# Optimization experiments

Hardware: AMD Instinct MI355X
Metric: run time of the kernel (lower is better)

## Reference

```python
"""Hybrid streaming-encoder block (1 layer): adaLN-conditioned sandwich-normed
single mixer sub-layer whose mixing width is split into two parallel head groups,
(A) gated linear attention (GLA, chunked, chunk-causal) and (B) multi-head latent
attention (DeepSeek-V3 MLA, low-rank q / kv with decoupled rotary key,
block-causal chunk mask). Both groups read the same normalised + modulated input
through ONE combined input projection, each branch is SiLU-gated (Mamba style),
and the concatenated head-group outputs go through ONE output projection.

Inputs:  x (BATCH, SEQ, D_MODEL) f32, c (BATCH, D_MODEL) f32,
         positions (BATCH, SEQ) int32 (absolute stream positions, for rotary)
Output:  (BATCH, SEQ, D_MODEL)
"""
import jax, jax.numpy as jnp
from jax import lax
import numpy as np

D_MODEL = 4096
BATCH = 1
SEQ = 8192
DEPTH = 1

CHUNK = 64
Q_BLOCK = 128

D_MIX = D_MODEL
GLA_WIDTH = D_MIX // 2
GLA_HEADS = 16
GLA_DV = GLA_WIDTH // GLA_HEADS
GLA_DK = GLA_DV // 2
GLA_GATE_RANK = 16
GLA_GATE_TAU = 16.0

MLA_WIDTH = D_MIX - GLA_WIDTH
MLA_HEADS = 16
MLA_DV = MLA_WIDTH // MLA_HEADS
MLA_DN = 128
MLA_DR = 64
MLA_Q_RANK = 1536
MLA_KV_RANK = 512
ROPE_THETA = 10000.0

IN_SPLITS = (
    GLA_HEADS * GLA_DK,
    GLA_HEADS * GLA_DK,
    GLA_WIDTH,
    GLA_GATE_RANK,
    GLA_WIDTH,
    MLA_Q_RANK,
    MLA_KV_RANK,
    MLA_DR,
    MLA_WIDTH,
)
IN_WIDTH = sum(IN_SPLITS)

EPS = 1e-6


def rms_norm(t, g):
    tf = t.astype(jnp.float32)
    y = tf * lax.rsqrt(jnp.mean(tf * tf, axis=-1, keepdims=True) + EPS)
    return (y * g.astype(jnp.float32)).astype(t.dtype)


def apply_rope(t, cos, sin):
    tf = t.astype(jnp.float32)
    t1, t2 = jnp.split(tf, 2, axis=-1)
    return jnp.concatenate([t1 * cos - t2 * sin, t2 * cos + t1 * sin], axis=-1).astype(t.dtype)


def gla_chunk_causal(q, k, v, log_a):
    """Chunked gated linear attention, chunk-causal.
    q, k, log_a: (B,S,H,DK); v: (B,S,H,DV). Every frame of chunk n reads the
    gated state at the end of chunk n:
      S_n = diag(prod_{r in n} a_r) S_{n-1} + sum_{s in n} (k_s * prod_{r>s, r in n} a_r)^T v_s
      o_t = q_t S_n.
    """
    B, S, H, DK = q.shape
    DV = v.shape[-1]
    N = S // CHUNK
    f32 = jnp.float32
    qc = q.reshape(B, N, CHUNK, H, DK).astype(f32)
    kc = k.reshape(B, N, CHUNK, H, DK).astype(f32)
    vc = v.reshape(B, N, CHUNK, H, DV).astype(f32)
    la = log_a.reshape(B, N, CHUNK, H, DK).astype(f32)
    lcum = jnp.cumsum(la, axis=2)
    ltot = lcum[:, :, -1]
    k_dec = kc * jnp.exp(ltot[:, :, None] - lcum)
    q_dec = qc * jnp.exp(ltot)[:, :, None]
    scores = jnp.einsum('bnchd,bnshd->bnhcs', qc, k_dec)
    o_intra = jnp.einsum('bnhcs,bnshv->bnchv', scores, vc)
    kv = jnp.einsum('bnshd,bnshv->bnhdv', k_dec, vc)

    def step(state, inp):
        decay, kv_n = inp
        return decay[..., None] * state + kv_n, state

    s0 = jnp.zeros((B, H, DK, DV), f32)
    _, s_before = lax.scan(step, s0, (jnp.exp(ltot).swapaxes(0, 1), kv.swapaxes(0, 1)))
    s_before = s_before.swapaxes(0, 1)
    o_inter = jnp.einsum('bnchd,bnhdv->bnchv', q_dec, s_before)
    return (o_intra + o_inter).reshape(B, S, H, DV).astype(v.dtype)


def mla_chunk_causal(q_nope, q_rope, k_nope, k_rope, v):
    """Softmax attention with decoupled rotary key, block-causal chunk mask,
    swept over query blocks of Q_BLOCK.
    q_nope, k_nope: (B,S,H,DN); q_rope: (B,S,H,DR); k_rope: (B,S,DR); v: (B,S,H,DV)
    """
    B, S, H, DN = q_nope.shape
    DR = q_rope.shape[-1]
    nb = S // Q_BLOCK
    scale = (DN + DR) ** -0.5
    key_chunk = jnp.arange(S) // CHUNK

    def block(args):
        qn, qr, i = args
        s = (jnp.einsum('bqhd,bkhd->bhqk', qn, k_nope)
             + jnp.einsum('bqhr,bkr->bhqk', qr, k_rope)).astype(jnp.float32) * scale
        q_chunk = (i * Q_BLOCK + jnp.arange(Q_BLOCK)) // CHUNK
        mask = key_chunk[None, :] <= q_chunk[:, None]
        s = jnp.where(mask[None, None], s, -jnp.inf)
        p = jax.nn.softmax(s, axis=-1).astype(v.dtype)
        return jnp.einsum('bhqk,bkhv->bqhv', p, v)

    qn_b = q_nope.reshape(B, nb, Q_BLOCK, H, DN).swapaxes(0, 1)
    qr_b = q_rope.reshape(B, nb, Q_BLOCK, H, DR).swapaxes(0, 1)
    out = lax.map(block, (qn_b, qr_b, jnp.arange(nb)))
    return out.swapaxes(0, 1).reshape(B, S, H, v.shape[-1])


def setup_inputs(seed: int = 0) -> dict:
    key = jax.random.key(seed)
    ks = jax.random.split(key, 20)
    f32 = jnp.float32
    nrm = lambda k, shape, s: jax.random.normal(k, shape, f32) * s
    x = nrm(ks[0], (BATCH, SEQ, D_MODEL), 1.0)
    c = nrm(ks[1], (BATCH, D_MODEL), 1.0)
    offset = jax.random.randint(ks[2], (BATCH, 1), 0, 4096, dtype=jnp.int32)
    positions = (offset + jnp.arange(SEQ, dtype=jnp.int32)[None, :]).astype(jnp.int32)
    w_ada = nrm(ks[3], (D_MODEL, 3 * D_MODEL), 0.5 * D_MODEL ** -0.5)
    b_ada = nrm(ks[4], (3 * D_MODEL,), 0.01)
    g_pre = 1.0 + nrm(ks[5], (D_MODEL,), 0.02)
    g_post = 1.0 + nrm(ks[6], (D_MODEL,), 0.02)
    w_in = nrm(ks[7], (D_MODEL, IN_WIDTH), D_MODEL ** -0.5)
    w_alpha_up = nrm(ks[8], (GLA_GATE_RANK, GLA_HEADS * GLA_DK), GLA_GATE_RANK ** -0.5)
    b_alpha = nrm(ks[9], (GLA_HEADS * GLA_DK,), 0.1)
    g_gla_out = 1.0 + nrm(ks[10], (GLA_DV,), 0.02)
    g_q_norm = 1.0 + nrm(ks[11], (MLA_Q_RANK,), 0.02)
    w_uq = nrm(ks[12], (MLA_Q_RANK, MLA_HEADS * (MLA_DN + MLA_DR)), MLA_Q_RANK ** -0.5)
    g_kv_norm = 1.0 + nrm(ks[13], (MLA_KV_RANK,), 0.02)
    w_ukv = nrm(ks[14], (MLA_KV_RANK, MLA_HEADS * (MLA_DN + MLA_DV)), MLA_KV_RANK ** -0.5)
    w_out = nrm(ks[15], (D_MIX, D_MODEL), D_MIX ** -0.5)
    return {"x": x, "c": c, "positions": positions, "w_ada": w_ada, "b_ada": b_ada,
            "g_pre": g_pre, "g_post": g_post, "w_in": w_in, "w_alpha_up": w_alpha_up,
            "b_alpha": b_alpha, "g_gla_out": g_gla_out, "g_q_norm": g_q_norm, "w_uq": w_uq,
            "g_kv_norm": g_kv_norm, "w_ukv": w_ukv, "w_out": w_out}


def reference(x, c, positions, w_ada, b_ada, g_pre, g_post, w_in, w_alpha_up, b_alpha,
              g_gla_out, g_q_norm, w_uq, g_kv_norm, w_ukv, w_out):
    B, S, D = x.shape
    half = MLA_DR // 2
    inv_freq = ROPE_THETA ** (-jnp.arange(half, dtype=jnp.float32) / half)
    ang = positions.astype(jnp.float32)[..., None] * inv_freq
    cos, sin = jnp.cos(ang), jnp.sin(ang)
    offsets = [int(o) for o in np.cumsum(IN_SPLITS)[:-1]]

    for _ in range(DEPTH):
        mod = jax.nn.silu(c) @ w_ada + b_ada
        shift, scale, gate = jnp.split(mod, 3, axis=-1)
        h = rms_norm(x, g_pre) * (1.0 + scale[:, None]) + shift[:, None]

        proj = h @ w_in
        (g_q, g_k, g_v, g_alr, g_gate,
         m_cq, m_ckv, m_kr, m_gate) = jnp.split(proj, offsets, axis=-1)

        q_a = g_q.reshape(B, S, GLA_HEADS, GLA_DK) * (GLA_DK ** -0.5)
        k_a = g_k.reshape(B, S, GLA_HEADS, GLA_DK)
        v_a = g_v.reshape(B, S, GLA_HEADS, GLA_DV)
        log_a = jax.nn.log_sigmoid((g_alr @ w_alpha_up + b_alpha).astype(jnp.float32)) / GLA_GATE_TAU
        log_a = log_a.reshape(B, S, GLA_HEADS, GLA_DK)
        o_a = gla_chunk_causal(q_a, k_a, v_a, log_a)
        o_a = rms_norm(o_a, g_gla_out).reshape(B, S, GLA_WIDTH) * jax.nn.silu(g_gate)

        q_b = (rms_norm(m_cq, g_q_norm) @ w_uq).reshape(B, S, MLA_HEADS, MLA_DN + MLA_DR)
        q_nope, q_rope = q_b[..., :MLA_DN], q_b[..., MLA_DN:]
        q_rope = apply_rope(q_rope, cos[:, :, None, :], sin[:, :, None, :])
        kv_b = (rms_norm(m_ckv, g_kv_norm) @ w_ukv).reshape(B, S, MLA_HEADS, MLA_DN + MLA_DV)
        k_nope, v_b = kv_b[..., :MLA_DN], kv_b[..., MLA_DN:]
        k_rope = apply_rope(m_kr, cos, sin)
        o_b = mla_chunk_causal(q_nope, q_rope, k_nope, k_rope, v_b)
        o_b = o_b.reshape(B, S, MLA_WIDTH) * jax.nn.silu(m_gate)

        mix = jnp.concatenate([o_a, o_b], axis=-1) @ w_out
        x = x + gate[:, None] * rms_norm(mix, g_post)
    return x
```

## Files before the change

### kernel.hip

```cpp
#include <hip/hip_runtime.h>
#include <cstdio>
#include <cstdint>

typedef unsigned short bf16_t;
typedef short bf16x8 __attribute__((ext_vector_type(8)));
typedef float f32x4 __attribute__((ext_vector_type(4)));
typedef float f32x2 __attribute__((ext_vector_type(2)));
typedef unsigned u32x4 __attribute__((ext_vector_type(4)));
typedef unsigned u32x2 __attribute__((ext_vector_type(2)));

constexpr int S = 8192, DM = 4096, NT = 512, NWAVES = 8;
constexpr int IN_WIDTH = 10320, NPROJ = 10240, NTHIN = 80;
constexpr int PC_GQ = 0, PC_GK = 1024, PC_GV = 2048, PC_GGATE = 4096, PC_MCQ = 6144, PC_MCKV = 7680, PC_MGATE = 8192;
constexpr int NQ = 3072, NKV = 4096, QRANK = 1536, KVRANK = 512;
constexpr int NCH = 128, GH = 16;
constexpr float EPS = 1e-6f;
constexpr float C2 = 0.07216878364870322f * 1.4426950408889634f;

constexpr size_t MiB = 1u << 20;
constexpr size_t WS_CTL = 0, CTL_ZERO_BYTES = 256 * 1024, WS_MODP = 1 * MiB, WS_ROPE = 2 * MiB, WS_SSQQ = 4 * MiB, WS_SSQKV = 5 * MiB, WS_SSQMIX = 6 * MiB, WS_DECAY = 8 * MiB, WS_THIN = 9 * MiB,
                 WS_KR = 12 * MiB, WS_WTALL = 16 * MiB, WS_WTUQ = 97 * MiB, WS_WTUKV = 106 * MiB, WS_WTOUT = 110 * MiB, WS_H = 142 * MiB, WS_PROJ = 206 * MiB,
                 WS_Q = 366 * MiB, WS_KV = 414 * MiB, WS_KVN = 478 * MiB, WS_SN = 542 * MiB, WS_MIXIN = 574 * MiB, WS_MIX = 142 * MiB  , WS_END = 638 * MiB;
constexpr int CW_BAR = 4096;

__device__ __forceinline__ float bf2f(bf16_t b) { return __uint_as_float((unsigned)b << 16); }
__device__ __forceinline__ unsigned f2bf(float f) { unsigned u = __float_as_uint(f); return (u + 0x7fffu + ((u >> 16) & 1u)) >> 16; }
__device__ __forceinline__ unsigned pk2(float lo, float hi) { return f2bf(lo) | (f2bf(hi) << 16); }
__device__ __forceinline__ float silu_f(float x) { return x / (1.f + __expf(-x)); }
__device__ __forceinline__ float wave_sum(float v) {
#pragma unroll
    for (int o = 1; o < 64; o <<= 1) v += __shfl_xor(v, o);
    return v;
}

namespace pg8 {
#define PG8_LAS __attribute__((address_space(3)))
constexpr int BM = 256, BK = 64, HALF = 128, HTB = HALF * BK * 2  , STAGE_BYTES = 8 * HTB, NXCD = 8, WGM = 8;

__host__ __device__ __forceinline__ int lds_byte(int r, int c) { const int st = (r >> 4) * 2 + (c >> 5), rr = r & 15, cc = c & 31, ob = rr * 64 + cc * 2; return st * 1024 + (ob ^ (((ob >> 9) & 1) << 5)); }
__host__ __device__ __forceinline__ void stage_rc(int b, int& R, int& C) { const int st = b / 1024, sb = b % 1024, swz = sb ^ (((sb >> 9) & 1) << 5); R = (st >> 1) * 16 + swz / 64; C = (st & 1) * 32 + (swz % 64) / 2; }
__host__ __device__ __forceinline__ int perm32(int rho) { const int n = rho >> 4, i = rho & 15; return 8 * (i >> 2) + 4 * n + (i & 3); }

struct Unit { int pm, pn; };
struct Gemm { const bf16_t* A; const bf16_t* Bt; int M, N, K, lda; };

struct StaticOrder {
    int nM, nN, nwg, G, c;
    __host__ __device__ void init(int M, int N, int G_, int c_) { nM = M / BM; nN = N / BM; nwg = nM * nN; G = G_; c = c_; }
    __host__ __device__ bool next(int i, Unit& u) const {
        const long L = (long)i * G + c; if (L >= nwg) return false;
        int wgid = (int)L; { const int q = nwg / NXCD, r = nwg % NXCD, xcd = wgid % NXCD, off = wgid / NXCD; wgid = (xcd < r ? xcd * (q + 1) : r * (q + 1) + (xcd - r) * q) + off; }
        const int nig = WGM * nN, gid = wgid / nig, fm = gid * WGM, gsz = (nM - fm) < WGM ? (nM - fm) : WGM;
        u.pm = fm + ((wgid % nig) % gsz); u.pn = (wgid % nig) / gsz; return true;
    }
    __device__ __forceinline__ void a_ready(const Unit&) const {}
    __device__ __forceinline__ void done(const Unit&) const {}
};

struct SplitOrderQ {
    int x, j, ok;
    __host__ __device__ void init(int v, int G) { x = v >> 5; j = v & 31; ok = (G == 256); }
    __host__ __device__ bool next(int i, Unit& u) const {
        if (!ok) return false;
        int idx; if (j < 16) { if (i > 1) return false; idx = 2 * j + i; } else { if (i > 0) return false; idx = 32 + (j - 16); }
        u.pm = 4 * x + idx / 12; u.pn = idx % 12; return true; }
    __device__ __forceinline__ void a_ready(const Unit&) const {}
    __device__ __forceinline__ void done(const Unit&) const {}
};
struct SplitOrderKV {
    int x, j, ok;
    __host__ __device__ void init(int v, int G) { x = v >> 5; j = v & 31; ok = (G == 256); }
    __host__ __device__ bool next(int i, Unit& u) const {
        if (!ok) return false;
        int idx; if (j < 16) { if (i > 0) return false; idx = j; } else { if (i > 2) return false; idx = 16 + 3 * (j - 16) + i; }
        u.pm = 4 * x + (idx >> 4); u.pn = idx & 15; return true; }
    __device__ __forceinline__ void a_ready(const Unit&) const {}
    __device__ __forceinline__ void done(const Unit&) const {}
};

typedef float f32x2_t __attribute__((ext_vector_type(2))); typedef __bf16 bf16x2_t __attribute__((ext_vector_type(2)));
__device__ __forceinline__ unsigned cvt_pk_bf16(float lo, float hi) { f32x2_t v = {lo, hi}; bf16x2_t b = __builtin_convertvector(v, bf16x2_t); return __builtin_bit_cast(unsigned, b); }
__device__ __forceinline__ u32x4 pack8v(f32x4 v0, f32x4 v1) { u32x4 w; w.x = cvt_pk_bf16(v0[0], v0[1]); w.y = cvt_pk_bf16(v0[2], v0[3]); w.z = cvt_pk_bf16(v1[0], v1[1]); w.w = cvt_pk_bf16(v1[2], v1[3]); return w; }
__device__ __forceinline__ float sumsq8(f32x4 a, f32x4 b) { return (a[0] * a[0] + a[1] * a[1]) + (a[2] * a[2] + a[3] * a[3]) + (b[0] * b[0] + b[1] * b[1]) + (b[2] * b[2] + b[3] * b[3]); }

struct EpiProjF {
    static constexpr bool PERM = true, AFTER_DRAIN = false;
    bf16_t* O; float* SSQQ; float* SSQKV;
    __device__ __forceinline__ void operator()(const f32x4 (&acc)[2][2][4][2], const Unit& u, int wr, int wc, int fr, int fq) const {
        const int row0 = u.pm * BM + wr * 64 + fr, col0 = u.pn * BM + wc * 32 + 8 * fq;
        const bool sq = u.pn >= 24 && u.pn < 32;
#pragma unroll
        for (int ai = 0; ai < 2; ++ai)
#pragma unroll
            for (int m = 0; m < 4; ++m) { const int row = row0 + ai * HALF + m * 16; bf16_t* rowp = O + (size_t)row * NPROJ + col0;
#pragma unroll
                for (int bj = 0; bj < 2; ++bj) *(u32x4*)(rowp + bj * HALF) = pack8v(acc[ai][bj][m][0], acc[ai][bj][m][1]);
                if (sq) { float s = sumsq8(acc[ai][0][m][0], acc[ai][0][m][1]) + sumsq8(acc[ai][1][m][0], acc[ai][1][m][1]);
                    s += __shfl_xor(s, 16); s += __shfl_xor(s, 32);
                    if (fq == 0) { if (u.pn < 30) SSQQ[(size_t)row * 24 + (u.pn - 24) * 4 + wc] = s; else SSQKV[(size_t)row * 8 + (u.pn - 30) * 4 + wc] = s; } } }
    }
};
struct EpiQF {
    static constexpr bool PERM = true, AFTER_DRAIN = false;
    bf16_t* O; const float* SSQQ; const f32x2* ROPE;
    __device__ __forceinline__ void operator()(const f32x4 (&acc)[2][2][4][2], const Unit& u, int wr, int wc, int fr, int fq) const {
        const int row0 = u.pm * BM + wr * 64 + fr, col0 = u.pn * BM + wc * 32 + 8 * fq;
        const bool rope = u.pn >= 8;
#pragma unroll
        for (int ai = 0; ai < 2; ++ai)
#pragma unroll
            for (int m = 0; m < 4; ++m) { const int row = row0 + ai * HALF + m * 16;
                const f32x4* sp = (const f32x4*)(SSQQ + (size_t)row * 24); f32x4 t = sp[0];
#pragma unroll
                for (int i = 1; i < 6; ++i) t = t + sp[i];
                const float r = C2 / sqrtf(((t[0] + t[1]) + (t[2] + t[3])) * (1.f / QRANK) + EPS);
                bf16_t* rowp = O + (size_t)row * NQ + col0;
#pragma unroll
                for (int bj = 0; bj < 2; ++bj) { f32x4 v0 = acc[ai][bj][m][0] * r, v1 = acc[ai][bj][m][1] * r;
                    if (rope) { const int i0 = ((col0 + bj * HALF) & 63) >> 1; const f32x4* cp = (const f32x4*)(ROPE + (size_t)row * 32 + i0); const f32x4 c01 = cp[0], c23 = cp[1];
                        const f32x4 w0 = {v0[0] * c01[0] - v0[1] * c01[1], v0[1] * c01[0] + v0[0] * c01[1], v0[2] * c01[2] - v0[3] * c01[3], v0[3] * c01[2] + v0[2] * c01[3]};
                        const f32x4 w1 = {v1[0] * c23[0] - v1[1] * c23[1], v1[1] * c23[0] + v1[0] * c23[1], v1[2] * c23[2] - v1[3] * c23[3], v1[3] * c23[2] + v1[2] * c23[3]};
                        v0 = w0; v1 = w1; }
                    *(u32x4*)(rowp + bj * HALF) = pack8v(v0, v1); } }
    }
};
struct EpiKVF {
    static constexpr bool PERM = true, AFTER_DRAIN = false;
    bf16_t* O; const float* SSQKV;
    __device__ __forceinline__ void operator()(const f32x4 (&acc)[2][2][4][2], const Unit& u, int wr, int wc, int fr, int fq) const {
        const int row0 = u.pm * BM + wr * 64 + fr, col0 = u.pn * BM + wc * 32 + 8 * fq;
#pragma unroll
        for (int ai = 0; ai < 2; ++ai)
#pragma unroll
            for (int m = 0; m < 4; ++m) { const int row = row0 + ai * HALF + m * 16;
                const f32x4* sp = (const f32x4*)(SSQKV + (size_t)row * 8); const f32x4 t = sp[0] + sp[1];
                const float r = 1.0f / sqrtf(((t[0] + t[1]) + (t[2] + t[3])) * (1.f / KVRANK) + EPS);
                bf16_t* rowp = O + (size_t)row * NKV + col0;
#pragma unroll
                for (int bj = 0; bj < 2; ++bj) *(u32x4*)(rowp + bj * HALF) = pack8v(acc[ai][bj][m][0] * r, acc[ai][bj][m][1] * r); }
    }
};
struct EpiMixF {
    static constexpr bool PERM = true, AFTER_DRAIN = false;
    bf16_t* O; float* SSQMIX;
    __device__ __forceinline__ void operator()(const f32x4 (&acc)[2][2][4][2], const Unit& u, int wr, int wc, int fr, int fq) const {
        const int row0 = u.pm * BM + wr * 64 + fr, col0 = u.pn * BM + wc * 32 + 8 * fq;
#pragma unroll
        for (int ai = 0; ai < 2; ++ai)
#pragma unroll
// ... 591 lines not shown
    ATT_STG_INIT();
    ATT_QLOAD(h, qb * QB);
    ATT_SLOAD(h, 0); ATT_VMW(); ATT_SWRITE_K(0);
    __syncthreads();
}
__device__ __forceinline__ void block(const Tensors& T, int h, int qb, int hn, int qbn, char* lds, Seam& S) {
    int tid = threadIdx.x; asm volatile("" : "+v"(tid));
    const int wid = __builtin_amdgcn_readfirstlane(tid >> 6), lane = tid & 63, r32 = lane & 31, hi = lane >> 5;
    const int NT = 4 * qb + 4, nact = 4 * qb + (wid >> 1) + 1;
    char* V_lds = lds; char* K_lds = lds + LDS_K;
    float* ws = (float*)(lds + LDS_WS) + wid * 64; float* li_l = ws, * al_l = ws + 32;
    float m_reg = -1e30f, l_reg = 0; f32x16 o[4] = {};
    ATT_STG_INIT();
    const int vb0 = (int)(uintptr_t)V_lds + v_rd_base(lane);
#define RESC(a) do { if (__any((a) < 1.f)) { if (hi == 0) al_l[r32] = (a); asm volatile("s_waitcnt lgkmcnt(0)" ::: "memory");              \
                     _Pragma("unroll") for (int d_ = 0; d_ < 4; ++d_) _Pragma("unroll") for (int r = 0; r < 16; ++r) o[d_][r] *= al_l[crow(r, hi)]; } } while (0)
#define ACT(t) ((t) < nact)
    f32x16 pA0, pA1, pB0, pB1; float alA, alB; bf16x8 pa0, pa1, pa2, pa3;
    char* qlds = lds + LDS_QR + wid * 4096 + lane * 16;
#pragma unroll
    for (int d0 = 0; d0 < 4; ++d0) *reinterpret_cast<bf16x8*>(qlds + d0 * 1024) = S.qr[8 + d0];
    ATT_SWRITE_V(0); SBAR();
    ATT_SLOAD(h, KVBLK);
    SBAR(); qkt<0>(pA0, pA1, K_lds, r32, hi, S.qr, qlds);
    partialSM(pA0, pA1, m_reg, alA, ACT(0));
    ATT_VMW(); ATT_SWRITE_V(1); ATT_SWRITE_K(1);
    __syncthreads();
#define HALF_STEP(PX0, PX1, alX, PY0, PY1, alY, t, KB, VB, SB) do {                                                      \
        SBAR(); if ((t) + 1 < NT) { ATT_SLOAD(h, ((t) + 1) * KVBLK); SBAR(); }                                           \
        qkt_fsm<KB>(PX0, PX1, K_lds, r32, hi, S.qr, qlds, PY0, PY1, alY, l_reg, pa0, pa1, pa2, pa3); SBAR();             \
        pv_tile<VB>(o, vb0, pa0, pa1, pa2, pa3); partialSM(PX0, PX1, m_reg, alX, ACT(t));                          \
        __syncthreads();                                                                                                  \
        if ((t) + 1 < NT) { ATT_VMW(); ATT_SWRITE_V(SB); ATT_SWRITE_K(SB); }                                             \
        RESC(alX); __syncthreads(); } while (0)
    for (int t = 1; t + 1 < NT; t += 2) {
        HALF_STEP(pB0, pB1, alB, pA0, pA1, alA, t, 1, 0, 0);
        HALF_STEP(pA0, pA1, alA, pB0, pB1, alB, t + 1, 0, 1, 1);
    }
    SBAR(); qkt<1>(pB0, pB1, K_lds, r32, hi, S.qr, qlds); SBAR();
    ATT_QLOAD_N(hn, qbn * QB); SBAR();
    finishSM(pA0, pA1, alA, l_reg, pa0, pa1, pa2, pa3); SBAR();
    pv_tile<0>(o, vb0, pa0, pa1, pa2, pa3);
    partialSM(pB0, pB1, m_reg, alB, ACT(NT - 1)); __syncthreads(); RESC(alB);
    ATT_SLOAD(hn, 0); ATT_QLOAD_R(hn, qbn * QB); SBAR();
    finishSM(pB0, pB1, alB, l_reg, pa0, pa1, pa2, pa3); SBAR(); pv_tile<1>(o, vb0, pa0, pa1, pa2, pa3);
    SBAR(); ATT_VMWN(4); ATT_SWRITE_K(0); SBAR();
    if (hi == 0) li_l[r32] = l_reg; asm volatile("s_waitcnt lgkmcnt(0)" ::: "memory");
    float rli[16];
#pragma unroll
    for (int r = 0; r < 16; ++r) rli[r] = __builtin_amdgcn_rcpf(li_l[crow(r, hi)]);
    const size_t rowb = (size_t)qb * QB + wid * QBLK;
#pragma unroll
    for (int r = 0; r < 16; ++r) { const size_t row = rowb + crow(r, hi);
        const bf16_t* gp = T.PROJ + row * NPROJ + PC_MGATE + h * 128 + r32; bf16_t* op = T.MIXIN + row * DM + 2048 + h * 128 + r32;
#pragma unroll
        for (int d0 = 0; d0 < 4; ++d0) { const float g = bf2f(__builtin_nontemporal_load(gp + d0 * 32)); const float v = o[d0][r] * rli[r] * (g * __builtin_amdgcn_rcpf(1.f + __builtin_amdgcn_exp2f(-1.4426950408889634f * g)));
            const float vn = __shfl_xor(v, 1);
            if ((r32 & 1) == 0) *(unsigned*)(op + d0 * 32) = cvtpk(v, vn); } }
    __syncthreads();
#undef RESC
#undef ACT
#undef HALF_STEP
}
__device__ __forceinline__ void phase(const Tensors& T, char* lds, int vcu, int G) {
    Seam S;
    const int nitems = GH * 16;
    int it = vcu; if (it >= nitems) return;
    int h = it >> 4, s = it & 15, pass = 0;
    prime(T, h, s, lds, S);
    for (;;) {
        const int qb = pass ? 31 - s : s;
        int hn = h, sn = s, passn = pass + 1, itn = it;
        const bool more_pass = pass == 0, more_item = it + G < nitems, last = !more_pass && !more_item;
        if (!more_pass) { passn = 0; itn = more_item ? it + G : it; hn = itn >> 4; sn = itn & 15; }
        const int qbn = last ? qb : (passn ? 31 - sn : sn);
        block(T, h, qb, last ? h : hn, qbn, lds, S);
        if (last) break;
        h = hn; s = sn; pass = passn; it = itn;
    }
}
#undef ATT_KOFF
#undef ATT_VMW
#undef ATT_OPQ
#undef ATT_VMWN
#undef ATT_SLOAD
#undef ATT_STG_INIT
#undef ATT_SWRITE_K
#undef ATT_SWRITE_V
#undef ATT_QLOAD
#undef ATT_QLOAD_N
#undef ATT_QLOAD_R
#undef SBAR
}


namespace glaf {
typedef float f32x16 __attribute__((ext_vector_type(16)));
__device__ __forceinline__ int crow(int r, int hi) { return (r & 3) + 8 * (r >> 2) + 4 * hi; }
typedef float f32x2_t __attribute__((ext_vector_type(2))); typedef __bf16 bf16x2_t __attribute__((ext_vector_type(2)));
__device__ __forceinline__ unsigned cvtpk(float lo, float hi) { f32x2_t v = {lo, hi}; bf16x2_t b = __builtin_convertvector(v, bf16x2_t); return __builtin_bit_cast(unsigned, b); }
__device__ __forceinline__ float log_sigmoid_f(float z) { const float t = __builtin_amdgcn_exp2f(-1.4426950408889634f * fabsf(z)); return fminf(z, 0.f) - 0.6931471805599453f * __builtin_amdgcn_logf(1.f + t); }
__device__ __forceinline__ float exp_f(float v) { return __builtin_amdgcn_exp2f(1.4426950408889634f * v); }
__device__ __forceinline__ float silu_fast(float x) { return x * __builtin_amdgcn_rcpf(1.f + __builtin_amdgcn_exp2f(-1.4426950408889634f * x)); }
template <int CTRL> __device__ __forceinline__ float dpp_add(float v) { return v + __builtin_bit_cast(float, __builtin_amdgcn_update_dpp(0, __builtin_bit_cast(int, v), CTRL, 0xf, 0xf, false)); }
__device__ __forceinline__ float row32_sum(float v) {
    v = dpp_add<0xB1>(v);
    v = dpp_add<0x4E>(v);
    v = dpp_add<0x141>(v);
    v = dpp_add<0x140>(v);
    return v + __shfl_xor(v, 16);
}
__device__ __forceinline__ int v_st(int k, int c) { const int kk = (k & ~0xC) | ((k & 4) << 1) | ((k & 8) >> 1); return ((kk >> 3) * 4 + (c >> 5)) * 512 + ((kk & 7) * 32 + (c & 31)) * 2; }
__device__ __forceinline__ int v_rd_base(int lane) { return ((lane & 3) << 3) | (((lane >> 2) & 3) << 6) | (((lane >> 4) & 1) << 5) | (((lane >> 5) & 1) << 8); }
typedef short s16x4 __attribute__((ext_vector_type(4)));
__device__ __forceinline__ void gla1(const bf16_t* __restrict__ PROJ, const float* __restrict__ THIN, const float* __restrict__ w_up, const float* __restrict__ b_alpha,
                                     bf16_t* __restrict__ KVNb, float* __restrict__ DECAY, float* ldsf, int vcu, int G) {
    int tid = threadIdx.x; asm volatile("" : "+v"(tid));
    const int wave = __builtin_amdgcn_readfirstlane(tid >> 6), lane = tid & 63, r32 = lane & 31, hi = lane >> 5;
    char* wb = (char*)ldsf + wave * 16384;
    float* wl = (float*)(wb + 8192);
    const int vb0 = (int)(uintptr_t)wb + v_rd_base(lane);
    for (int item = vcu * NWAVES + wave; item < NCH * GH; item += G * NWAVES) {
        const int n = item >> 4, h = item & 15, row0 = n * 64;
        bf16x8 kreg[8], vreg[16]; f32x4 treg[4];
#pragma unroll
        for (int i = 0; i < 8; ++i) { const int id = lane + 64 * i; kreg[i] = __builtin_nontemporal_load((const bf16x8*)(PROJ + (size_t)(row0 + (id >> 3)) * NPROJ + PC_GK + h * 64 + (id & 7) * 8)); }
#pragma unroll
        for (int i = 0; i < 4; ++i) { const int id = lane + 64 * i; const float* tp = THIN + (size_t)(row0 + (id >> 2)) * NTHIN + (id & 3) * 4;
            treg[i] = (*(const f32x4*)tp + *(const f32x4*)(tp + (size_t)S * NTHIN)) + (*(const f32x4*)(tp + 2 * (size_t)S * NTHIN) + *(const f32x4*)(tp + 3 * (size_t)S * NTHIN)); }
        float w[16];
#pragma unroll
        for (int r = 0; r < 16; ++r) w[r] = w_up[r * 1024 + h * 64 + lane];
        const float bias = b_alpha[h * 64 + lane];
#pragma unroll
        for (int i = 0; i < 16; ++i) { const int id = lane + 64 * i; vreg[i] = __builtin_nontemporal_load((const bf16x8*)(PROJ + (size_t)(row0 + (id >> 4)) * NPROJ + PC_GV + h * 128 + (id & 15) * 8)); }
#pragma unroll
        for (int i = 0; i < 8; ++i) *(bf16x8*)(wb + (lane + 64 * i) * 16) = kreg[i];
#pragma unroll
        for (int i = 0; i < 4; ++i) *(f32x4*)(wl + (lane + 64 * i) * 4) = treg[i];
        asm volatile("s_waitcnt lgkmcnt(0)" ::: "memory");
        float lc[64]; float cum = 0.f;
#pragma unroll
        for (int f = 0; f < 64; ++f) { float z = bias;
#pragma unroll
            for (int q = 0; q < 4; ++q) { const f32x4 a = *(const f32x4*)(wl + f * 16 + q * 4); z += a[0] * w[4 * q] + a[1] * w[4 * q + 1] + a[2] * w[4 * q + 2] + a[3] * w[4 * q + 3]; }
            cum += log_sigmoid_f(z) * (1.f / 16.f); lc[f] = cum; }
        DECAY[(size_t)item * 64 + lane] = exp_f(cum);
        const bf16_t* kl = (const bf16_t*)wb + lane;
        unsigned pk[32];
#pragma unroll
        for (int i = 0; i < 32; ++i) { const float k0 = bf2f(kl[(2 * i) * 64]) * exp_f(cum - lc[2 * i]), k1 = bf2f(kl[(2 * i + 1) * 64]) * exp_f(cum - lc[2 * i + 1]); pk[i] = cvtpk(k0, k1); }
        u32x4 fa0[4], fa1[4];
#pragma unroll
        for (int s = 0; s < 4; ++s)
#pragma unroll
            for (int i = 0; i < 4; ++i) { auto rr = __builtin_amdgcn_permlane32_swap(pk[8 * s + i], pk[8 * s + 4 + i], false, false); fa0[s][i] = rr[0]; fa1[s][i] = rr[1]; }
        asm volatile("s_waitcnt lgkmcnt(0)" ::: "memory");
#pragma unroll
        for (int i = 0; i < 16; ++i) { const int id = lane + 64 * i; *(bf16x8*)(wb + v_st(id >> 4, (id & 15) * 8)) = vreg[i]; }
        asm volatile("s_waitcnt lgkmcnt(0)" ::: "memory");
        bf16_t* op = KVNb + (size_t)item * 8192;
#define G1_TR(dst, off) asm volatile("ds_read_b64_tr_b16 %0, %1 offset:%2" : "=&v"(dst) : "v"(vb0), "i"(off) : "memory")
#define G1_B(b) do { s16x4 l0, l1, l2, l3, h0, h1, h2, h3; constexpr int b_ = (b) * 512;                                                   \
            G1_TR(l0, b_); G1_TR(h0, b_ + 2048); G1_TR(l1, b_ + 4096); G1_TR(h1, b_ + 6144); G1_TR(l2, b_ + 8192); G1_TR(h2, b_ + 10240); G1_TR(l3, b_ + 12288); G1_TR(h3, b_ + 14336); \
            asm volatile("s_waitcnt lgkmcnt(0)" ::: "memory"); __builtin_amdgcn_sched_barrier(0);                                         \
            const bf16x8 v0 = {l0[0], l0[1], l0[2], l0[3], h0[0], h0[1], h0[2], h0[3]}, v1 = {l1[0], l1[1], l1[2], l1[3], h1[0], h1[1], h1[2], h1[3]};     \
            const bf16x8 v2 = {l2[0], l2[1], l2[2], l2[3], h2[0], h2[1], h2[2], h2[3]}, v3 = {l3[0], l3[1], l3[2], l3[3], h3[0], h3[1], h3[2], h3[3]};     \
            f32x16 a0 = {}, a1 = {};                                                                                                         \
            a0 = __builtin_amdgcn_mfma_f32_32x32x16_bf16(__builtin_bit_cast(bf16x8, fa0[0]), v0, a0, 0, 0, 0); a1 = __builtin_amdgcn_mfma_f32_32x32x16_bf16(__builtin_bit_cast(bf16x8, fa1[0]), v0, a1, 0, 0, 0); \
            a0 = __builtin_amdgcn_mfma_f32_32x32x16_bf16(__builtin_bit_cast(bf16x8, fa0[1]), v1, a0, 0, 0, 0); a1 = __builtin_amdgcn_mfma_f32_32x32x16_bf16(__builtin_bit_cast(bf16x8, fa1[1]), v1, a1, 0, 0, 0); \
            a0 = __builtin_amdgcn_mfma_f32_32x32x16_bf16(__builtin_bit_cast(bf16x8, fa0[2]), v2, a0, 0, 0, 0); a1 = __builtin_amdgcn_mfma_f32_32x32x16_bf16(__builtin_bit_cast(bf16x8, fa1[2]), v2, a1, 0, 0, 0); \
            a0 = __builtin_amdgcn_mfma_f32_32x32x16_bf16(__builtin_bit_cast(bf16x8, fa0[3]), v3, a0, 0, 0, 0); a1 = __builtin_amdgcn_mfma_f32_32x32x16_bf16(__builtin_bit_cast(bf16x8, fa1[3]), v3, a1, 0, 0, 0); \
            bf16_t* orow = op + (32 * (b) + r32) * 64 + 4 * hi;                                       \
            _Pragma("unroll") for (int g_ = 0; g_ < 4; ++g_) {                                                                              \
                u32x2 w0, w1; w0.x = cvtpk(a0[4 * g_], a0[4 * g_ + 1]); w0.y = cvtpk(a0[4 * g_ + 2], a0[4 * g_ + 3]); w1.x = cvtpk(a1[4 * g_], a1[4 * g_ + 1]); w1.y = cvtpk(a1[4 * g_ + 2], a1[4 * g_ + 3]); \
                *(u32x2*)(orow + 8 * g_) = w0; *(u32x2*)(orow + 32 + 8 * g_) = w1; } } while (0)
        G1_B(0); G1_B(1); G1_B(2); G1_B(3);
#undef G1_B
#undef G1_TR
        asm volatile("s_waitcnt lgkmcnt(0)" ::: "memory");
    }
}
__device__ __forceinline__ void gla2(const bf16_t* __restrict__ KVNb, const float* __restrict__ DECAY, bf16_t* __restrict__ SN, int vcu, int G) {
    for (int e = vcu * NT + threadIdx.x; e < GH * 128 * 64; e += G * NT) {
        const int h = e / 8192, dk = e & 63;
        float st = 0.f;
#pragma unroll 16
        for (int n = 0; n < NCH; ++n) { const size_t off = (size_t)n * (GH * 8192) + e; st = DECAY[(size_t)(n * GH + h) * 64 + dk] * st + bf2f(__builtin_nontemporal_load(KVNb + off)); SN[off] = (bf16_t)f2bf(st); }
    }
}
__device__ __forceinline__ void gla3(const bf16_t* __restrict__ PROJ, const bf16_t* __restrict__ SN, const float* __restrict__ g_gla, bf16_t* __restrict__ MIXIN, float* ldsf, int vcu, int G) {
    int tid = threadIdx.x; asm volatile("" : "+v"(tid));
    const int wave = __builtin_amdgcn_readfirstlane(tid >> 6), lane = tid & 63, r32 = lane & 31, hi = lane >> 5;
    char* wb = (char*)ldsf + wave * 16384;
    for (int item = vcu * NWAVES + wave; item < NCH * GH; item += G * NWAVES) {
        const int n = item >> 4, h = item & 15, row0 = n * 64;
        bf16x8 qa[2][4], sb0[4], sb1[4]; float gl[4];
        const bf16_t* sp = SN + ((size_t)item * 128 + r32) * 64 + 8 * hi;
        { bf16x8 greg[16];
#pragma unroll
          for (int i = 0; i < 16; ++i) { const int id = lane + 64 * i; greg[i] = __builtin_nontemporal_load((const bf16x8*)(PROJ + (size_t)(row0 + (id >> 4)) * NPROJ + PC_GGATE + h * 128 + (id & 15) * 8)); }
#pragma unroll
          for (int b = 0; b < 4; ++b) gl[b] = g_gla[32 * b + r32];
#pragma unroll
          for (int fb = 0; fb < 2; ++fb)
#pragma unroll
            for (int s = 0; s < 4; ++s) qa[fb][s] = __builtin_nontemporal_load((const bf16x8*)(PROJ + (size_t)(row0 + 32 * fb + r32) * NPROJ + PC_GQ + h * 64 + 16 * s + 8 * hi));
#pragma unroll
          for (int s = 0; s < 4; ++s) sb0[s] = __builtin_nontemporal_load((const bf16x8*)(sp + 16 * s));
#pragma unroll
          for (int i = 0; i < 16; ++i) *(bf16x8*)(wb + (lane + 64 * i) * 16) = greg[i]; }
        __builtin_amdgcn_sched_barrier(0);
        f32x16 acc[2][4];
#define G3_MM(b, SB) do { _Pragma("unroll") for (int fb = 0; fb < 2; ++fb) { f32x16 a = {};                                                  \
            _Pragma("unroll") for (int s = 0; s < 4; ++s) a = __builtin_amdgcn_mfma_f32_32x32x16_bf16(qa[fb][s], SB[s], a, 0, 0, 0); acc[fb][b] = a; } } while (0)
#define G3_LD(b, SB) do { _Pragma("unroll") for (int s = 0; s < 4; ++s) SB[s] = __builtin_nontemporal_load((const bf16x8*)(sp + (size_t)(32 * (b)) * 64 + 16 * s)); } while (0)
        G3_LD(1, sb1); G3_MM(0, sb0); __builtin_amdgcn_sched_barrier(0);
        G3_LD(2, sb0); G3_MM(1, sb1); __builtin_amdgcn_sched_barrier(0);
        G3_LD(3, sb1); G3_MM(2, sb0); __builtin_amdgcn_sched_barrier(0);
        G3_MM(3, sb1);
#undef G3_MM
#undef G3_LD
        asm volatile("s_waitcnt lgkmcnt(0)" ::: "memory");
#pragma unroll
        for (int fb = 0; fb < 2; ++fb)
#pragma unroll
            for (int r = 0; r < 16; ++r) {
                float ss = (acc[fb][0][r] * acc[fb][0][r] + acc[fb][1][r] * acc[fb][1][r]) + (acc[fb][2][r] * acc[fb][2][r] + acc[fb][3][r] * acc[fb][3][r]);
                ss = row32_sum(ss);
                const float rstd = __builtin_amdgcn_rsqf(ss * (1.f / 128.f) + EPS);
                bf16_t* gp = (bf16_t*)(wb + (32 * fb + crow(r, hi)) * 256) + r32;
#pragma unroll
                for (int b = 0; b < 4; ++b) { const float g = bf2f(gp[32 * b]); const float v = acc[fb][b][r] * rstd * gl[b] * silu_fast(g);
                    gp[32 * b] = (bf16_t)cvtpk(v, 0.f); } }
        asm volatile("s_waitcnt lgkmcnt(0)" ::: "memory");
#pragma unroll
        for (int i = 0; i < 16; ++i) { const int id = lane + 64 * i; *(u32x4*)(MIXIN + (size_t)(row0 + (id >> 4)) * DM + h * 128 + (id & 15) * 8) = *(const u32x4*)(wb + id * 16); }
        asm volatile("s_waitcnt lgkmcnt(0)" ::: "memory");
    }
}
}


struct Args { const void* in[16]; float* out; unsigned char* ws; int ph_lo, ph_hi; };
__global__ void __launch_bounds__(NWAVES * 64, 2) mega_fwd(Args args) {
    extern __shared__ __attribute__((aligned(16))) unsigned char lds[];
    LAS unsigned char* ldsl = (LAS unsigned char*)lds;
    float* ldsf = (float*)lds;
    const int tid = threadIdx.x;
    const int G = gridDim.x; const int bx = blockIdx.x; const int vcu = (G % 8 == 0) ? (bx % 8) * (G / 8) + bx / 8 : bx;
    unsigned char* ws = args.ws;
    const float* x = (const float*)args.in[0]; const float* c = (const float*)args.in[1]; const int* pos = (const int*)args.in[2];
    const float* w_ada = (const float*)args.in[3]; const float* b_ada = (const float*)args.in[4]; const float* g_pre = (const float*)args.in[5]; const float* g_post = (const float*)args.in[6];
    const float* w_in = (const float*)args.in[7]; const float* w_up = (const float*)args.in[8]; const float* b_alpha = (const float*)args.in[9]; const float* g_gla = (const float*)args.in[10];
    const float* g_qn = (const float*)args.in[11]; const float* w_uq = (const float*)args.in[12]; const float* g_kvn = (const float*)args.in[13]; const float* w_ukv = (const float*)args.in[14]; const float* w_out = (const float*)args.in[15];
    float* out = args.out;
    float* MODP = (float*)(ws + WS_MODP); f32x2* ROPE = (f32x2*)(ws + WS_ROPE); float* SSQQ = (float*)(ws + WS_SSQQ); float* SSQKV = (float*)(ws + WS_SSQKV); float* SSQMIX = (float*)(ws + WS_SSQMIX);
    float* DECAY = (float*)(ws + WS_DECAY); float* THIN = (float*)(ws + WS_MIXIN)  ; bf16_t* KR = (bf16_t*)(ws + WS_KR);
    bf16_t* WTALL = (bf16_t*)(ws + WS_WTALL); bf16_t* WTUQ = (bf16_t*)(ws + WS_WTUQ); bf16_t* WTUKV = (bf16_t*)(ws + WS_WTUKV); bf16_t* WTOUT = (bf16_t*)(ws + WS_WTOUT);
    bf16_t* H = (bf16_t*)(ws + WS_H); bf16_t* PROJ = (bf16_t*)(ws + WS_PROJ); bf16_t* Q = (bf16_t*)(ws + WS_Q); bf16_t* KV = (bf16_t*)(ws + WS_KV);
    float* KVN = (float*)(ws + WS_KVN); bf16_t* SN = (bf16_t*)(ws + WS_SN); bf16_t* MIXIN = (bf16_t*)(ws + WS_MIXIN); float* MIX = (float*)(ws + WS_MIX);

    for (int u = tid; u < (LDS_BYTES - LDSCTL_OFF) / 4; u += NWAVES * 64) ((LAS unsigned*)(ldsl + LDSCTL_OFF))[u] = 0u;
    __syncthreads();
    const int lo = args.ph_lo, hi = args.ph_hi;
    unsigned* barw = (unsigned*)(ws + WS_CTL) + CW_BAR + lo * XCD_BAR_WORDS;
    XcdBarrier bar; bar.bar = barw; bar.x = 0; bar.st = nullptr;
    if (hi - lo > 1) bar = xcd_barrier_post(barw, (volatile LAS unsigned*)(ldsl + MISC_OFF) + 8);
#ifndef PH_MASK
#define PH_MASK 0xFF
#endif
#define IN(k) (((PH_MASK >> (k)) & 1) && lo <= (k) && (k) < hi)
#define GRID_BAR(k) do { if (IN(k) && IN((k) + 1)) xcd_barrier(bar); } while (0)
#ifndef REPEAT_MASK
#define REPEAT_MASK 0
#endif
#define REP(b) for (int rep_ = 0; rep_ < 1 + ((REPEAT_MASK >> (b)) & 1); ++rep_)

    if (IN(0)) REP(0) { const P0Args a{w_in, w_uq, w_ukv, w_out, g_qn, g_kvn, c, w_ada, pos, WTALL, WTUQ, WTUKV, WTOUT, MODP, ROPE}; p0_prologue(a, ldsf, vcu, G); }
    GRID_BAR(0);
    if (IN(1)) REP(1) p1_hnorm(x, g_pre, MODP, b_ada, H, ldsf, vcu, G);
    GRID_BAR(1);
    if (IN(2)) REP(2) {
        pg8::Gemm g{H, WTALL, S, NPROJ, DM, DM}; pg8::StaticOrder So; So.init(S, NPROJ, G, bx);
        pg8::EpiProjF E{PROJ, SSQQ, SSQKV};
        pg8::gemm_phase<pg8::EpiProjF, pg8::StaticOrder, true, true>(ldsl, g, So, E);
        thin_gemm(H, WTALL + (size_t)NPROJ * DM, THIN, ldsf, vcu, G);
#ifdef PROBE_THIN2
        for (int r_ = 0; r_ < PROBE_THIN2; ++r_) thin_gemm(H, WTALL + (size_t)NPROJ * DM, THIN, ldsf, vcu, G);
#endif
    }
    GRID_BAR(2);
    if (IN(3)) {
        if (G == 256) {
            REP(3) { pg8::Gemm g{PROJ + PC_MCQ, WTUQ, S, NQ, QRANK, NPROJ}; pg8::SplitOrderQ So; So.init(vcu, G);
              pg8::EpiQF E{Q, SSQQ, ROPE};
              pg8::gemm_phase<pg8::EpiQF, pg8::SplitOrderQ, true, true>(ldsl, g, So, E); }
            REP(3) { pg8::Gemm g{PROJ + PC_MCKV, WTUKV, S, NKV, KVRANK, NPROJ}; pg8::SplitOrderKV So; So.init(vcu, G);
              pg8::EpiKVF E{KV, SSQKV};
              pg8::gemm_phase<pg8::EpiKVF, pg8::SplitOrderKV, true, true>(ldsl, g, So, E); }
        } else {
            { pg8::Gemm g{PROJ + PC_MCQ, WTUQ, S, NQ, QRANK, NPROJ}; pg8::StaticOrder So; So.init(S, NQ, G, bx);
              pg8::EpiQF E{Q, SSQQ, ROPE};
              pg8::gemm_phase<pg8::EpiQF, pg8::StaticOrder, true, true>(ldsl, g, So, E); }
            { pg8::Gemm g{PROJ + PC_MCKV, WTUKV, S, NKV, KVRANK, NPROJ}; pg8::StaticOrder So; So.init(S, NKV, G, bx);
              pg8::EpiKVF E{KV, SSQKV};
              pg8::gemm_phase<pg8::EpiKVF, pg8::StaticOrder, true, true>(ldsl, g, So, E); }
        }
        REP(4) p3_krope(THIN, ROPE, KR, vcu, G);
        REP(4) glaf::gla1(PROJ, THIN, w_up, b_alpha, (bf16_t*)KVN, DECAY, ldsf, vcu, G);
    }
    GRID_BAR(3);
    if (IN(4)) {
        REP(6) glaf::gla2((const bf16_t*)KVN, DECAY, SN, vcu, G);
        REP(5) { const att::Tensors T{Q, KV, KR, PROJ, MIXIN}; att::phase(T, (char*)lds, vcu, G); }
    }
    GRID_BAR(4);
    if (IN(5)) REP(7) glaf::gla3(PROJ, SN, g_gla, MIXIN, ldsf, vcu, G);
    GRID_BAR(5);
    if (IN(6)) REP(8) {
        pg8::Gemm g{MIXIN, WTOUT, S, DM, DM, DM}; pg8::StaticOrder So; So.init(S, DM, G, bx);
        pg8::EpiMixF E{(bf16_t*)MIX, SSQMIX};
        pg8::gemm_phase<pg8::EpiMixF, pg8::StaticOrder, true, true>(ldsl, g, So, E);
    }
    GRID_BAR(6);
    if (IN(7)) { REP(9) p7_final(x, (const bf16_t*)MIX, SSQMIX, g_post, MODP, b_ada, out, ldsf, vcu, G);
        if (hi - lo > 1 && xb_ld(&barw[XB_TMO]) != 0u) { for (int m = vcu * NWAVES + (tid >> 6); m < S; m += G * NWAVES) if ((tid & 63) == 0) out[(size_t)m * DM] = __builtin_nanf(""); } }
#undef IN
#undef GRID_BAR
}


extern "C" void kernel_launch(void* const* d_in, const int* in_sizes, int n_in, void* d_out, int out_size, void* d_ws, size_t ws_size, hipStream_t stream) {
    static int grid = 0;
    if (grid == 0) {
        if (n_in != 16 || in_sizes[0] != S * DM || out_size != S * DM || ws_size < WS_END) { fprintf(stderr, "kernel_launch: unexpected shapes (n_in %d, in0 %d, out %d, ws %zu)\n", n_in, n_in > 0 ? in_sizes[0] : -1, out_size, ws_size); grid = -1; return; }
        int dev = 0, cus = 0, per_cu = 0;
        if (hipGetDevice(&dev) != hipSuccess || hipDeviceGetAttribute(&cus, hipDeviceAttributeMultiprocessorCount, dev) != hipSuccess) { fprintf(stderr, "kernel_launch: device query failed\n"); grid = -1; return; }
        if (hipFuncSetAttribute((const void*)mega_fwd, hipFuncAttributeMaxDynamicSharedMemorySize, LDS_BYTES) != hipSuccess) { fprintf(stderr, "kernel_launch: hipFuncSetAttribute failed\n"); grid = -1; return; }
        if (hipOccupancyMaxActiveBlocksPerMultiprocessor(&per_cu, (const void*)mega_fwd, NWAVES * 64, LDS_BYTES) != hipSuccess || per_cu < 1) fprintf(stderr, "kernel_launch: note: occupancy query reports %d workgroups per CU\n", per_cu);
        (void)hipGetLastError();
        grid = cus;
    }
    if (grid < 0) return;
    (void)hipMemsetAsync((char*)d_ws + WS_CTL, 0, CTL_ZERO_BYTES, stream);
    Args a{};
    for (int i = 0; i < 16; ++i) a.in[i] = d_in[i];
    a.out = (float*)d_out; a.ws = (unsigned char*)d_ws;
    for (int p = 0; p < N_PHASES; ) { int e = p + 1; while (e < N_PHASES && !((CUT_MASK >> (e - 1)) & 1)) ++e;
        a.ph_lo = p; a.ph_hi = e; hipLaunchKernelGGL(mega_fwd, dim3(grid), dim3(NWAVES * 64), LDS_BYTES, stream, a); p = e; }
#ifdef PROBE_ATT_LAUNCH
    (void)hipFuncSetAttribute((const void*)probe_attn, hipFuncAttributeMaxDynamicSharedMemorySize, LDS_BYTES);
    hipLaunchKernelGGL(probe_attn, dim3(grid), dim3(NWAVES * 64), LDS_BYTES, stream, a);
#endif
#ifdef PROBE_PHASE
    a.ph_lo = PROBE_PHASE; a.ph_hi = PROBE_PHASE + 1; hipLaunchKernelGGL(mega_fwd, dim3(grid), dim3(NWAVES * 64), LDS_BYTES, stream, a);
#endif
    const hipError_t le = hipPeekAtLastError();
    if (le != hipSuccess) fprintf(stderr, "kernel_launch: launch failed: %s\n", hipGetErrorName(le));
}
```

Baseline: 1.498 ms.

## Store GLA projection outputs head-major and compact MLA projection buffer

The projection GEMM epilogue now scatters the GLA q/k/v/gate columns into separate head-major contiguous buffers (per head, S x 64 or S x 128). The MLA columns go into a narrower 4096-wide row-major buffer. The GLA kernels (gla1, gla3), the MLA up-projections and the attention gate read are updated to use the new layouts and strides, so per-chunk, per-head tiles become contiguous reads instead of strided rows of a 10240-wide matrix. The cost is a more scattered, less coalesced write pattern in the GEMM epilogue and extra address computation per tile.

```diff
diff --git a/kernel.hip b/kernel.hip
--- a/kernel.hip
+++ b/kernel.hip
@@ -13,6 +13,8 @@
 constexpr int IN_WIDTH = 10320, NPROJ = 10240, NTHIN = 80;
 constexpr int PC_GQ = 0, PC_GK = 1024, PC_GV = 2048, PC_GGATE = 4096, PC_MCQ = 6144, PC_MCKV = 7680, PC_MGATE = 8192;
 constexpr int NQ = 3072, NKV = 4096, QRANK = 1536, KVRANK = 512;
+constexpr int PW = 4096, PJ_MCQ = 0, PJ_MCKV = 1536, PJ_MGATE = 2048;
+constexpr size_t GT_Q = 0, GT_K = (size_t)16 * 8192 * 64, GT_V = 2 * GT_K, GT_G = GT_V + (size_t)16 * 8192 * 128, GT_END = GT_G + (size_t)16 * 8192 * 128;
 constexpr int NCH = 128, GH = 16;
 constexpr float EPS = 1e-6f;
 constexpr float C2 = 0.07216878364870322f * 1.4426950408889634f;
@@ -85,16 +87,24 @@
 
 struct EpiProjF {
     static constexpr bool PERM = true, AFTER_DRAIN = false;
-    bf16_t* O; float* SSQQ; float* SSQKV;
+    bf16_t* O; float* SSQQ; float* SSQKV; bf16_t* GT;
     __device__ __forceinline__ void operator()(const f32x4 (&acc)[2][2][4][2], const Unit& u, int wr, int wc, int fr, int fq) const {
         const int row0 = u.pm * BM + wr * 64 + fr, col0 = u.pn * BM + wc * 32 + 8 * fq;
         const bool sq = u.pn >= 24 && u.pn < 32;
+        bf16_t* base[2]; int pitch;
+#pragma unroll
+        for (int bj = 0; bj < 2; ++bj) { const int c = col0 + bj * HALF;
+            if (u.pn < 4)       { base[bj] = GT + GT_Q + (size_t)(c >> 6) * S * 64 + (c & 63); pitch = 64; }
+            else if (u.pn < 8)  { const int cc = c - PC_GK;    base[bj] = GT + GT_K + (size_t)(cc >> 6) * S * 64 + (cc & 63); pitch = 64; }
+            else if (u.pn < 16) { const int cc = c - PC_GV;    base[bj] = GT + GT_V + (size_t)(cc >> 7) * S * 128 + (cc & 127); pitch = 128; }
+            else if (u.pn < 24) { const int cc = c - PC_GGATE; base[bj] = GT + GT_G + (size_t)(cc >> 7) * S * 128 + (cc & 127); pitch = 128; }
+            else                { base[bj] = O + (c - PC_MCQ); pitch = PW; } }
 #pragma unroll
         for (int ai = 0; ai < 2; ++ai)
 #pragma unroll
-            for (int m = 0; m < 4; ++m) { const int row = row0 + ai * HALF + m * 16; bf16_t* rowp = O + (size_t)row * NPROJ + col0;
-#pragma unroll
-                for (int bj = 0; bj < 2; ++bj) *(u32x4*)(rowp + bj * HALF) = pack8v(acc[ai][bj][m][0], acc[ai][bj][m][1]);
+            for (int m = 0; m < 4; ++m) { const int row = row0 + ai * HALF + m * 16;
+#pragma unroll
+                for (int bj = 0; bj < 2; ++bj) *(u32x4*)(base[bj] + (size_t)row * pitch) = pack8v(acc[ai][bj][m][0], acc[ai][bj][m][1]);
                 if (sq) { float s = sumsq8(acc[ai][0][m][0], acc[ai][0][m][1]) + sumsq8(acc[ai][1][m][0], acc[ai][1][m][1]);
                     s += __shfl_xor(s, 16); s += __shfl_xor(s, 32);
                     if (fq == 0) { if (u.pn < 30) SSQQ[(size_t)row * 24 + (u.pn - 24) * 4 + wc] = s; else SSQKV[(size_t)row * 8 + (u.pn - 30) * 4 + wc] = s; } } }
@@ -792,7 +802,7 @@
     const size_t rowb = (size_t)qb * QB + wid * QBLK;
 #pragma unroll
     for (int r = 0; r < 16; ++r) { const size_t row = rowb + crow(r, hi);
-        const bf16_t* gp = T.PROJ + row * NPROJ + PC_MGATE + h * 128 + r32; bf16_t* op = T.MIXIN + row * DM + 2048 + h * 128 + r32;
+        const bf16_t* gp = T.PROJ + row * PW + PJ_MGATE + h * 128 + r32; bf16_t* op = T.MIXIN + row * DM + 2048 + h * 128 + r32;
 #pragma unroll
         for (int d0 = 0; d0 < 4; ++d0) { const float g = bf2f(__builtin_nontemporal_load(gp + d0 * 32)); const float v = o[d0][r] * rli[r] * (g * __builtin_amdgcn_rcpf(1.f + __builtin_amdgcn_exp2f(-1.4426950408889634f * g)));
             const float vn = __shfl_xor(v, 1);
@@ -864,7 +874,7 @@
         const int n = item >> 4, h = item & 15, row0 = n * 64;
         bf16x8 kreg[8], vreg[16]; f32x4 treg[4];
 #pragma unroll
-        for (int i = 0; i < 8; ++i) { const int id = lane + 64 * i; kreg[i] = __builtin_nontemporal_load((const bf16x8*)(PROJ + (size_t)(row0 + (id >> 3)) * NPROJ + PC_GK + h * 64 + (id & 7) * 8)); }
+        for (int i = 0; i < 8; ++i) { const int id = lane + 64 * i; kreg[i] = __builtin_nontemporal_load((const bf16x8*)(PROJ + GT_K + ((size_t)h * S + row0) * 64 + id * 8)); }
 #pragma unroll
         for (int i = 0; i < 4; ++i) { const int id = lane + 64 * i; const float* tp = THIN + (size_t)(row0 + (id >> 2)) * NTHIN + (id & 3) * 4;
             treg[i] = (*(const f32x4*)tp + *(const f32x4*)(tp + (size_t)S * NTHIN)) + (*(const f32x4*)(tp + 2 * (size_t)S * NTHIN) + *(const f32x4*)(tp + 3 * (size_t)S * NTHIN)); }
@@ -873,7 +883,7 @@
         for (int r = 0; r < 16; ++r) w[r] = w_up[r * 1024 + h * 64 + lane];
         const float bias = b_alpha[h * 64 + lane];
 #pragma unroll
-        for (int i = 0; i < 16; ++i) { const int id = lane + 64 * i; vreg[i] = __builtin_nontemporal_load((const bf16x8*)(PROJ + (size_t)(row0 + (id >> 4)) * NPROJ + PC_GV + h * 128 + (id & 15) * 8)); }
+        for (int i = 0; i < 16; ++i) { const int id = lane + 64 * i; vreg[i] = __builtin_nontemporal_load((const bf16x8*)(PROJ + GT_V + ((size_t)h * S + row0) * 128 + id * 8)); }
 #pragma unroll
         for (int i = 0; i < 8; ++i) *(bf16x8*)(wb + (lane + 64 * i) * 16) = kreg[i];
 #pragma unroll
@@ -939,13 +949,13 @@
         const bf16_t* sp = SN + ((size_t)item * 128 + r32) * 64 + 8 * hi;
         { bf16x8 greg[16];
 #pragma unroll
-          for (int i = 0; i < 16; ++i) { const int id = lane + 64 * i; greg[i] = __builtin_nontemporal_load((const bf16x8*)(PROJ + (size_t)(row0 + (id >> 4)) * NPROJ + PC_GGATE + h * 128 + (id & 15) * 8)); }
+          for (int i = 0; i < 16; ++i) { const int id = lane + 64 * i; greg[i] = __builtin_nontemporal_load((const bf16x8*)(PROJ + GT_G + ((size_t)h * S + row0) * 128 + id * 8)); }
 #pragma unroll
           for (int b = 0; b < 4; ++b) gl[b] = g_gla[32 * b + r32];
 #pragma unroll
           for (int fb = 0; fb < 2; ++fb)
 #pragma unroll
-            for (int s = 0; s < 4; ++s) qa[fb][s] = __builtin_nontemporal_load((const bf16x8*)(PROJ + (size_t)(row0 + 32 * fb + r32) * NPROJ + PC_GQ + h * 64 + 16 * s + 8 * hi));
+            for (int s = 0; s < 4; ++s) qa[fb][s] = __builtin_nontemporal_load((const bf16x8*)(PROJ + GT_Q + ((size_t)h * S + row0 + 32 * fb + r32) * 64 + 16 * s + 8 * hi));
 #pragma unroll
           for (int s = 0; s < 4; ++s) sb0[s] = __builtin_nontemporal_load((const bf16x8*)(sp + 16 * s));
 #pragma unroll
@@ -998,7 +1008,7 @@
     float* MODP = (float*)(ws + WS_MODP); f32x2* ROPE = (f32x2*)(ws + WS_ROPE); float* SSQQ = (float*)(ws + WS_SSQQ); float* SSQKV = (float*)(ws + WS_SSQKV); float* SSQMIX = (float*)(ws + WS_SSQMIX);
     float* DECAY = (float*)(ws + WS_DECAY); float* THIN = (float*)(ws + WS_MIXIN)  ; bf16_t* KR = (bf16_t*)(ws + WS_KR);
     bf16_t* WTALL = (bf16_t*)(ws + WS_WTALL); bf16_t* WTUQ = (bf16_t*)(ws + WS_WTUQ); bf16_t* WTUKV = (bf16_t*)(ws + WS_WTUKV); bf16_t* WTOUT = (bf16_t*)(ws + WS_WTOUT);
-    bf16_t* H = (bf16_t*)(ws + WS_H); bf16_t* PROJ = (bf16_t*)(ws + WS_PROJ); bf16_t* Q = (bf16_t*)(ws + WS_Q); bf16_t* KV = (bf16_t*)(ws + WS_KV);
+    bf16_t* H = (bf16_t*)(ws + WS_H); bf16_t* PROJ = (bf16_t*)(ws + WS_PROJ)  ; bf16_t* GLAT = (bf16_t*)(ws + WS_PROJ + 64 * MiB); bf16_t* Q = (bf16_t*)(ws + WS_Q); bf16_t* KV = (bf16_t*)(ws + WS_KV);
     float* KVN = (float*)(ws + WS_KVN); bf16_t* SN = (bf16_t*)(ws + WS_SN); bf16_t* MIXIN = (bf16_t*)(ws + WS_MIXIN); float* MIX = (float*)(ws + WS_MIX);
 
     for (int u = tid; u < (LDS_BYTES - LDSCTL_OFF) / 4; u += NWAVES * 64) ((LAS unsigned*)(ldsl + LDSCTL_OFF))[u] = 0u;
@@ -1023,7 +1033,7 @@
     GRID_BAR(1);
     if (IN(2)) REP(2) {
         pg8::Gemm g{H, WTALL, S, NPROJ, DM, DM}; pg8::StaticOrder So; So.init(S, NPROJ, G, bx);
-        pg8::EpiProjF E{PROJ, SSQQ, SSQKV};
+        pg8::EpiProjF E{PROJ, SSQQ, SSQKV, GLAT};
         pg8::gemm_phase<pg8::EpiProjF, pg8::StaticOrder, true, true>(ldsl, g, So, E);
         thin_gemm(H, WTALL + (size_t)NPROJ * DM, THIN, ldsf, vcu, G);
 #ifdef PROBE_THIN2
@@ -1033,22 +1043,22 @@
     GRID_BAR(2);
     if (IN(3)) {
         if (G == 256) {
-            REP(3) { pg8::Gemm g{PROJ + PC_MCQ, WTUQ, S, NQ, QRANK, NPROJ}; pg8::SplitOrderQ So; So.init(vcu, G);
+            REP(3) { pg8::Gemm g{PROJ + PJ_MCQ, WTUQ, S, NQ, QRANK, PW}; pg8::SplitOrderQ So; So.init(vcu, G);
               pg8::EpiQF E{Q, SSQQ, ROPE};
               pg8::gemm_phase<pg8::EpiQF, pg8::SplitOrderQ, true, true>(ldsl, g, So, E); }
-            REP(3) { pg8::Gemm g{PROJ + PC_MCKV, WTUKV, S, NKV, KVRANK, NPROJ}; pg8::SplitOrderKV So; So.init(vcu, G);
+            REP(3) { pg8::Gemm g{PROJ + PJ_MCKV, WTUKV, S, NKV, KVRANK, PW}; pg8::SplitOrderKV So; So.init(vcu, G);
               pg8::EpiKVF E{KV, SSQKV};
               pg8::gemm_phase<pg8::EpiKVF, pg8::SplitOrderKV, true, true>(ldsl, g, So, E); }
         } else {
-            { pg8::Gemm g{PROJ + PC_MCQ, WTUQ, S, NQ, QRANK, NPROJ}; pg8::StaticOrder So; So.init(S, NQ, G, bx);
+            { pg8::Gemm g{PROJ + PJ_MCQ, WTUQ, S, NQ, QRANK, PW}; pg8::StaticOrder So; So.init(S, NQ, G, bx);
               pg8::EpiQF E{Q, SSQQ, ROPE};
               pg8::gemm_phase<pg8::EpiQF, pg8::StaticOrder, true, true>(ldsl, g, So, E); }
-            { pg8::Gemm g{PROJ + PC_MCKV, WTUKV, S, NKV, KVRANK, NPROJ}; pg8::StaticOrder So; So.init(S, NKV, G, bx);
+            { pg8::Gemm g{PROJ + PJ_MCKV, WTUKV, S, NKV, KVRANK, PW}; pg8::StaticOrder So; So.init(S, NKV, G, bx);
               pg8::EpiKVF E{KV, SSQKV};
               pg8::gemm_phase<pg8::EpiKVF, pg8::StaticOrder, true, true>(ldsl, g, So, E); }
         }
         REP(4) p3_krope(THIN, ROPE, KR, vcu, G);
-        REP(4) glaf::gla1(PROJ, THIN, w_up, b_alpha, (bf16_t*)KVN, DECAY, ldsf, vcu, G);
+        REP(4) glaf::gla1(GLAT, THIN, w_up, b_alpha, (bf16_t*)KVN, DECAY, ldsf, vcu, G);
     }
     GRID_BAR(3);
     if (IN(4)) {
@@ -1056,7 +1066,7 @@
         REP(5) { const att::Tensors T{Q, KV, KR, PROJ, MIXIN}; att::phase(T, (char*)lds, vcu, G); }
     }
     GRID_BAR(4);
-    if (IN(5)) REP(7) glaf::gla3(PROJ, SN, g_gla, MIXIN, ldsf, vcu, G);
+    if (IN(5)) REP(7) glaf::gla3(GLAT, SN, g_gla, MIXIN, ldsf, vcu, G);
     GRID_BAR(5);
     if (IN(6)) REP(8) {
         pg8::Gemm g{MIXIN, WTOUT, S, DM, DM, DM}; pg8::StaticOrder So; So.init(S, DM, G, bx);
```

New measurement: 1.489 ms, median of 3. Within noise of the previous version (-0.6%).
